# Optimization experiments

Measured on AMD Instinct MI355X. Metric: run time of the kernel, lower is better.

## Reference

```python
import math
import jax, jax.numpy as jnp
from jax import lax

D_MODEL = 1024
BATCH = 16
SEQ = 2048
DEPTH = 1
DEC_BATCH = 32
DEC_SEQ = 32
PAST_LEN = 4096

CHUNK = 64
Q_BLOCK = 128
DIFF_HEADS = 4
HEAD_DIM = 64
DIFF_WIDTH = DIFF_HEADS * 2 * HEAD_DIM
GMLP_GROUPS = 4
GMLP_CHUNK = 128
GMLP_GROUP_DIM = 128
GMLP_WIDTH = GMLP_GROUPS * GMLP_GROUP_DIM
MIX_WIDTH = DIFF_WIDTH + GMLP_WIDTH
IN_COLS = 3 * DIFF_WIDTH + 2 * GMLP_WIDTH
D_FF = 2816
N_MEM = 256
MEM_HEADS = 4
MEM_HEAD_DIM = D_MODEL // MEM_HEADS
LN_EPS = 1e-5
ALPHA = (2 * DEPTH) ** 0.25
BETA = (8 * DEPTH) ** -0.25


F32 = jnp.float32


def layer_norm(h, g, b):
    h32 = h.astype(F32)
    mu = jnp.mean(h32, axis=-1, keepdims=True)
    var = jnp.mean(jnp.square(h32 - mu), axis=-1, keepdims=True)
    return ((h32 - mu) * lax.rsqrt(var + LN_EPS) * g.astype(F32) + b.astype(F32)).astype(h.dtype)


def post_norm(x, h, g, b):
    return layer_norm(ALPHA * x + h, g, b)


def swiglu_half(x, w_gu, w_down):
    gate, up = jnp.split(x @ w_gu, 2, axis=-1)
    return 0.5 * ((jax.nn.silu(gate) * up) @ w_down)


def lambda_init_for(layer_idx):
    return 0.8 - 0.6 * math.exp(-0.3 * layer_idx)


def diff_lambda(lq1, lk1, lq2, lk2, lam_init):
    return (jnp.exp(jnp.sum(lq1.astype(F32) * lk1.astype(F32)))
            - jnp.exp(jnp.sum(lq2.astype(F32) * lk2.astype(F32))) + lam_init)


def alibi_slopes():
    return jnp.exp2(-8.0 * jnp.arange(1, DIFF_HEADS + 1, dtype=F32) / DIFF_HEADS)


def diff_attention(q, k, v, q_start, lam):
    B, T = q.shape[0], q.shape[1]
    S = k.shape[1]
    qb = min(Q_BLOCK, T)
    nb = T // qb
    k_pos = jnp.arange(S, dtype=jnp.int32)
    slopes = alibi_slopes()
    scale = HEAD_DIM ** -0.5

    def block(args):
        q_blk, start = args
        q_pos = start + jnp.arange(qb, dtype=jnp.int32)
        s = jnp.einsum('bqhmd,bkhmd->bhmqk', q_blk, k).astype(F32) * scale
        dist = jnp.abs(q_pos[:, None] - k_pos[None, :]).astype(F32)
        allowed = (k_pos[None, :] // CHUNK) <= (q_pos[:, None] // CHUNK)
        s = s - slopes[None, :, None, None, None] * dist[None, None, None]
        s = jnp.where(allowed, s, -jnp.inf)
        p = jax.nn.softmax(s, axis=-1)
        a = p[:, :, 0] - lam * p[:, :, 1]
        return jnp.einsum('bhqk,bkhe->bqhe', a.astype(v.dtype), v)

    q_blocks = jnp.moveaxis(q.reshape(B, nb, qb, DIFF_HEADS, 2, HEAD_DIM), 1, 0)
    starts = q_start + qb * jnp.arange(nb, dtype=jnp.int32)
    out = lax.map(block, (q_blocks, starts))
    return jnp.moveaxis(out, 0, 1).reshape(B, T, DIFF_HEADS, 2 * HEAD_DIM)


def spatial_gating(u, v, ln_g, ln_b, ws, bs):
    B, T, _ = u.shape
    n = min(T, GMLP_CHUNK)
    nc = T // n
    v = layer_norm(v, ln_g, ln_b)
    vg = v.reshape(B, nc, n, GMLP_GROUPS, GMLP_GROUP_DIM)
    w = ws[:, :n, :n] * jnp.tril(jnp.ones((n, n), ws.dtype))
    mixed = jnp.einsum('gts,bcsgd->bctgd', w, vg) + bs[:, :n].T[None, None, :, :, None]
    out = u * mixed.reshape(B, T, GMLP_WIDTH)
    return out, vg.reshape(B, T, GMLP_GROUPS, GMLP_GROUP_DIM)


def cross_attention(x, mem_k, mem_v, wq, wo):
    B, T, _ = x.shape
    q = (x @ wq).reshape(B, T, MEM_HEADS, MEM_HEAD_DIM)
    s = jnp.einsum('bthd,bmhd->bhtm', q, mem_k).astype(F32) * (MEM_HEAD_DIM ** -0.5)
    p = jax.nn.softmax(s, axis=-1)
    o = jnp.einsum('bhtm,bmhd->bthd', p.astype(mem_v.dtype), mem_v).reshape(B, T, D_MODEL)
    return o @ wo


def trunk_layer(x, k_past, v_past, mem_k, mem_v, layer_idx, p):
    B, T, _ = x.shape
    x = post_norm(x, swiglu_half(x, p['ffn1_w_gu'], p['ffn1_w_down']), p['ln1_g'], p['ln1_b'])

    z = x @ p['w_in']
    q, k, v, gu, gv = jnp.split(
        z, [DIFF_WIDTH, 2 * DIFF_WIDTH, 3 * DIFF_WIDTH, 3 * DIFF_WIDTH + GMLP_WIDTH], axis=-1)
    q = q.reshape(B, T, DIFF_HEADS, 2, HEAD_DIM)
    k = k.reshape(B, T, DIFF_HEADS, 2, HEAD_DIM)
    v = v.reshape(B, T, DIFF_HEADS, 2 * HEAD_DIM)
    if k_past is None:
        q_start, k_all, v_all = 0, k, v
    else:
        q_start = k_past.shape[1]
        k_all = jnp.concatenate([k_past, k], axis=1)
        v_all = jnp.concatenate([v_past, v], axis=1)

    lam_init = lambda_init_for(layer_idx)
    lam = diff_lambda(p['lambda_q1'], p['lambda_k1'], p['lambda_q2'], p['lambda_k2'], lam_init)
    a = diff_attention(q, k_all, v_all, q_start, lam)
    a32 = a.astype(F32)
    a32 = a32 * lax.rsqrt(jnp.mean(jnp.square(a32), axis=-1, keepdims=True) + LN_EPS)
    a = (a32 * p['subln_g'].astype(F32) * (1.0 - lam_init)).astype(x.dtype).reshape(B, T, DIFF_WIDTH)

    g_out, v_rows = spatial_gating(jax.nn.gelu(gu), jax.nn.gelu(gv), p['gmlp_ln_g'], p['gmlp_ln_b'],
                                   p['gmlp_ws'], p['gmlp_bs'])

    mix = jnp.concatenate([a, g_out], axis=-1) @ p['w_out']
    x = post_norm(x, mix, p['ln2_g'], p['ln2_b'])
    x = post_norm(x, cross_attention(x, mem_k, mem_v, p['cross_wq'], p['cross_wo']), p['ln3_g'], p['ln3_b'])
    x = post_norm(x, swiglu_half(x, p['ffn2_w_gu'], p['ffn2_w_down']), p['ln4_g'], p['ln4_b'])
    return x, k, v, v_rows


def setup_inputs(seed: int = 0) -> dict:
    key = jax.random.key(seed)
    ks = iter(jax.random.split(key, 48))

    def nrm(shape, scale):
        return jax.random.normal(next(ks), shape, F32) * scale

    def gain(shape):
        return 1.0 + nrm(shape, 0.01)

    L = DEPTH
    return {
        "x_prompt": nrm((BATCH, SEQ, D_MODEL), 1.0),
        "x_sample": nrm((DEC_BATCH, DEC_SEQ, D_MODEL), 1.0),
        "cache_k": nrm((L, DEC_BATCH, PAST_LEN, DIFF_HEADS, 2, HEAD_DIM), 1.0),
        "cache_v": nrm((L, DEC_BATCH, PAST_LEN, DIFF_HEADS, 2 * HEAD_DIM), 1.0),
        "cache_mem_k": nrm((L, DEC_BATCH, N_MEM, MEM_HEADS, MEM_HEAD_DIM), 1.0),
        "cache_mem_v": nrm((L, DEC_BATCH, N_MEM, MEM_HEADS, MEM_HEAD_DIM), 1.0),
        "mem_prompt": nrm((BATCH, N_MEM, D_MODEL), 1.0),
        "ffn1_w_gu": nrm((L, D_MODEL, 2 * D_FF), D_MODEL ** -0.5),
        "ffn1_w_down": nrm((L, D_FF, D_MODEL), BETA * D_FF ** -0.5),
        "ln1_g": gain((L, D_MODEL)),
        "ln1_b": nrm((L, D_MODEL), 0.01),
        "w_in": nrm((L, D_MODEL, IN_COLS), D_MODEL ** -0.5),
        "lambda_q1": nrm((L, HEAD_DIM), 0.1),
        "lambda_k1": nrm((L, HEAD_DIM), 0.1),
        "lambda_q2": nrm((L, HEAD_DIM), 0.1),
        "lambda_k2": nrm((L, HEAD_DIM), 0.1),
        "subln_g": gain((L, 2 * HEAD_DIM)),
        "gmlp_ln_g": gain((L, GMLP_WIDTH)),
        "gmlp_ln_b": nrm((L, GMLP_WIDTH), 0.01),
        "gmlp_ws": nrm((L, GMLP_GROUPS, GMLP_CHUNK, GMLP_CHUNK), 0.05),
        "gmlp_bs": gain((L, GMLP_GROUPS, GMLP_CHUNK)),
        "w_out": nrm((L, MIX_WIDTH, D_MODEL), BETA * MIX_WIDTH ** -0.5),
        "ln2_g": gain((L, D_MODEL)),
        "ln2_b": nrm((L, D_MODEL), 0.01),
        "cross_wq": nrm((L, D_MODEL, D_MODEL), D_MODEL ** -0.5),
        "cross_wk": nrm((L, D_MODEL, D_MODEL), D_MODEL ** -0.5),
        "cross_wv": nrm((L, D_MODEL, D_MODEL), D_MODEL ** -0.5),
        "cross_wo": nrm((L, D_MODEL, D_MODEL), BETA * D_MODEL ** -0.5),
        "ln3_g": gain((L, D_MODEL)),
        "ln3_b": nrm((L, D_MODEL), 0.01),
        "ffn2_w_gu": nrm((L, D_MODEL, 2 * D_FF), D_MODEL ** -0.5),
        "ffn2_w_down": nrm((L, D_FF, D_MODEL), BETA * D_FF ** -0.5),
        "ln4_g": gain((L, D_MODEL)),
        "ln4_b": nrm((L, D_MODEL), 0.01),
    }


def reference(x_prompt, x_sample, cache_k, cache_v, cache_mem_k, cache_mem_v, mem_prompt,
              ffn1_w_gu, ffn1_w_down, ln1_g, ln1_b, w_in, lambda_q1, lambda_k1, lambda_q2, lambda_k2,
              subln_g, gmlp_ln_g, gmlp_ln_b, gmlp_ws, gmlp_bs, w_out, ln2_g, ln2_b,
              cross_wq, cross_wk, cross_wv, cross_wo, ln3_g, ln3_b,
              ffn2_w_gu, ffn2_w_down, ln4_g, ln4_b):
    xp, xs = x_prompt, x_sample
    Bp = mem_prompt.shape[0]
    kp_l, vp_l, mkp_l, mvp_l, ks_l, vs_l, gvs_l = [], [], [], [], [], [], []
    for l in range(DEPTH):
        p = {
            'ffn1_w_gu': ffn1_w_gu[l], 'ffn1_w_down': ffn1_w_down[l], 'ln1_g': ln1_g[l], 'ln1_b': ln1_b[l],
            'w_in': w_in[l], 'lambda_q1': lambda_q1[l], 'lambda_k1': lambda_k1[l],
            'lambda_q2': lambda_q2[l], 'lambda_k2': lambda_k2[l], 'subln_g': subln_g[l],
            'gmlp_ln_g': gmlp_ln_g[l], 'gmlp_ln_b': gmlp_ln_b[l], 'gmlp_ws': gmlp_ws[l], 'gmlp_bs': gmlp_bs[l],
            'w_out': w_out[l], 'ln2_g': ln2_g[l], 'ln2_b': ln2_b[l],
            'cross_wq': cross_wq[l], 'cross_wo': cross_wo[l], 'ln3_g': ln3_g[l], 'ln3_b': ln3_b[l],
            'ffn2_w_gu': ffn2_w_gu[l], 'ffn2_w_down': ffn2_w_down[l], 'ln4_g': ln4_g[l], 'ln4_b': ln4_b[l],
        }
        mem_k = (mem_prompt @ cross_wk[l]).reshape(Bp, N_MEM, MEM_HEADS, MEM_HEAD_DIM)
        mem_v = (mem_prompt @ cross_wv[l]).reshape(Bp, N_MEM, MEM_HEADS, MEM_HEAD_DIM)
        xp, kp, vp, _ = trunk_layer(xp, None, None, mem_k, mem_v, l, p)
        xs, ks_new, vs_new, gv_new = trunk_layer(xs, cache_k[l], cache_v[l], cache_mem_k[l], cache_mem_v[l], l, p)
        kp_l.append(kp); vp_l.append(vp); mkp_l.append(mem_k); mvp_l.append(mem_v)
        ks_l.append(ks_new); vs_l.append(vs_new); gvs_l.append(gv_new)
    new_k_prompt = jnp.stack(kp_l)
    new_v_prompt = jnp.stack(vp_l)
    new_mem_k_prompt = jnp.stack(mkp_l)
    new_mem_v_prompt = jnp.stack(mvp_l)
    new_k_sample = jnp.stack(ks_l)
    new_v_sample = jnp.stack(vs_l)
    new_gmlp_v_sample = jnp.stack(gvs_l)
    return (xp, xs, new_k_prompt, new_v_prompt, new_mem_k_prompt, new_mem_v_prompt,
            new_k_sample, new_v_sample, new_gmlp_v_sample)
```

## Files before the change

### kernel.hip

```cpp
#include <hip/hip_runtime.h>
#include <hip/hip_cooperative_groups.h>
#include <cstdio>
#include <cstdint>
namespace cg = cooperative_groups;

#ifndef ONE_LAUNCH
#define ONE_LAUNCH 1
#endif

#define LAS __attribute__((address_space(3)))
#define GASP __attribute__((address_space(1)))
typedef unsigned short bf16_t;
typedef short bf16x8 __attribute__((ext_vector_type(8)));
typedef short s16x4 __attribute__((ext_vector_type(4)));
typedef short v4i16_t __attribute__((ext_vector_type(4)));
typedef float f32x2 __attribute__((ext_vector_type(2)));
typedef float f32x4 __attribute__((ext_vector_type(4)));
typedef float f32x16 __attribute__((ext_vector_type(16)));
typedef unsigned u32x2 __attribute__((ext_vector_type(2)));
typedef unsigned u32x4 __attribute__((ext_vector_type(4)));

constexpr int D = 1024, NP = 32768, NS = 1024, M = NP + NS, SEQ = 2048, PAST = 4096, DECS = 32;
constexpr int FF = 2816, INC = 2560;
constexpr float LN_EPS = 1e-5f, ALPHA = 1.189207115002721f, LOG2E = 1.4426950408889634f;
// ... 306 lines not shown
        if (ST) { row_stats_table(lds, ST, u.pm); ln_fold_fix<true>(acc, u, wr, wc, fr, fq, c1, c2, lds); }
        const int row0 = u.pm * BM + wr * 64 + fr, col0 = u.pn * BM + wc * 32 + 8 * fq;
#pragma unroll
        for (int ai = 0; ai < 2; ++ai)
#pragma unroll
            for (int m = 0; m < 4; ++m)
#pragma unroll
                for (int bj = 0; bj < 2; ++bj) { const f32x4 v0 = acc[ai][bj][m][0] * scale, v1 = acc[ai][bj][m][1] * scale;
                    u32x4 w; w.x = pk2(v0[0], v0[1]); w.y = pk2(v0[2], v0[3]); w.z = pk2(v1[0], v1[1]); w.w = pk2(v1[2], v1[3]);
                    *(GASP u32x4*)(O + (size_t)(row0 + ai * HALF + m * 16) * ldc + col0 + bj * HALF) = w; }
    }
};
struct EpiMem {
    static constexpr bool PERM = true;
    float* outk; float* outv; bf16_t* kb; bf16_t* vb;
    __device__ __forceinline__ void operator()(Acc& acc, const Unit& u, int wr, int wc, int fr, int fq, LAS unsigned char*) const {
        const int row0 = u.pm * BM + wr * 64 + fr; int colt = u.pn * BM; const bool isv = colt >= D; if (isv) colt -= D;
        float* of = isv ? outv : outk; bf16_t* ob = isv ? vb : kb;
        const int col0 = colt + wc * 32 + 8 * fq;
#pragma unroll
        for (int ai = 0; ai < 2; ++ai)
#pragma unroll
            for (int m = 0; m < 4; ++m)
#pragma unroll
                for (int bj = 0; bj < 2; ++bj) { const f32x4 v0 = acc[ai][bj][m][0], v1 = acc[ai][bj][m][1];
                    const size_t o = (size_t)(row0 + ai * HALF + m * 16) * D + col0 + bj * HALF;
                    *(GASP f32x4*)(of + o) = v0; *(GASP f32x4*)(of + o + 4) = v1;
                    u32x4 w; w.x = pk2(v0[0], v0[1]); w.y = pk2(v0[2], v0[3]); w.z = pk2(v1[0], v1[1]); w.w = pk2(v1[2], v1[3]);
                    *(GASP u32x4*)(ob + o) = w; }
    }
};
struct EpiIn {
    static constexpr bool PERM = true;
    bf16_t *qb, *kb, *vb, *ub; float* gvf; float* out; float qscale; const float* ST; const float* c1; const float* c2; float* gst;
    __device__ __forceinline__ void operator()(Acc& acc, const Unit& u, int wr, int wc, int fr, int fq, LAS unsigned char* lds) const {
        row_stats_table(lds, ST, u.pm); ln_fold_fix<true>(acc, u, wr, wc, fr, fq, c1, c2, lds);
        const int row0 = u.pm * BM + wr * 64 + fr; const int sec = u.pn >> 1; const int col0 = (u.pn & 1) * BM + wc * 32 + 8 * fq;
#pragma unroll
        for (int ai = 0; ai < 2; ++ai)
#pragma unroll
            for (int m = 0; m < 4; ++m) {
                const int row = row0 + ai * HALF + m * 16;
                float gs = 0.f, gq = 0.f;
#pragma unroll
                for (int bj = 0; bj < 2; ++bj) {
                    f32x4 v0 = acc[ai][bj][m][0], v1 = acc[ai][bj][m][1];
                    const size_t o = (size_t)row * 512 + col0 + bj * HALF;
                    if (sec == 0) { v0 = v0 * qscale; v1 = v1 * qscale; }
                    if (sec == 1) { float* of = (row < NP ? out + OUT_KP + (size_t)row * 512 : out + OUT_KS + (size_t)(row - NP) * 512) + col0 + bj * HALF; *(GASP f32x4*)of = v0; *(GASP f32x4*)(of + 4) = v1; }
                    if (sec == 2) { float* of = (row < NP ? out + OUT_VP + (size_t)row * 512 : out + OUT_VS + (size_t)(row - NP) * 512) + col0 + bj * HALF; *(GASP f32x4*)of = v0; *(GASP f32x4*)(of + 4) = v1; }
                    if (sec >= 3) {
#pragma unroll
                        for (int j = 0; j < 4; ++j) { v0[j] = gelu_f(v0[j]); v1[j] = gelu_f(v1[j]); }
                    }
                    if (sec == 4) { *(GASP f32x4*)(gvf + o) = v0; *(GASP f32x4*)(gvf + o + 4) = v1;
                        gs += ((v0[0] + v0[1]) + (v0[2] + v0[3])) + ((v1[0] + v1[1]) + (v1[2] + v1[3]));
                        gq += ((v0[0] * v0[0] + v0[1] * v0[1]) + (v0[2] * v0[2] + v0[3] * v0[3])) + ((v1[0] * v1[0] + v1[1] * v1[1]) + (v1[2] * v1[2] + v1[3] * v1[3])); }
                    else {
                        u32x4 w; w.x = pk2(v0[0], v0[1]); w.y = pk2(v0[2], v0[3]); w.z = pk2(v1[0], v1[1]); w.w = pk2(v1[2], v1[3]);
                        if (sec == 0) *(GASP u32x4*)(qb + o) = w; else if (sec == 1) *(GASP u32x4*)(kb + o) = w; else if (sec == 2) *(GASP u32x4*)(vb + o) = w; else *(GASP u32x4*)(ub + o) = w;
                    }
                }
                if (sec == 4) { gs += __shfl_xor(gs, 16); gs += __shfl_xor(gs, 32); gq += __shfl_xor(gq, 16); gq += __shfl_xor(gq, 32);
                    if (fq == 0) *(GASP f32x2*)(gst + (size_t)row * 16 + ((u.pn & 1) * 4 + wc) * 2) = (f32x2){gs, gq}; }
            }
    }
};

struct SplitKOrder {
    int S, Ks, G, c;
    __host__ __device__ bool next(int i, Unit& u) const {
        const int L = i * G + c; if (L >= 16 * S) return false;
        const int tile = L / S, ks = L - tile * S; u.pm = NP / BM + (tile >> 2); u.pn = tile & 3; u.kofs = ks * Ks; return true;
    }
};
struct EpiPartial {
    static constexpr bool PERM = false;
    float* slab; int Ks;
    __device__ __forceinline__ void operator()(Acc& acc, const Unit& u, int wr, int wc, int fr, int fq, LAS unsigned char*) const {
        float* base = slab + (size_t)(u.kofs / Ks) * NS * D; const int col0 = u.pn * BM + wc * 32 + 4 * fq;
#pragma unroll
        for (int ai = 0; ai < 2; ++ai)
#pragma unroll
            for (int m = 0; m < 4; ++m) { float* op = base + (size_t)(u.pm * BM - NP + ai * HALF + wr * 64 + m * 16 + fr) * D + col0;
#pragma unroll
                for (int bj = 0; bj < 2; ++bj)
#pragma unroll
                    for (int n = 0; n < 2; ++n) *(GASP f32x4*)(op + bj * HALF + n * 16) = acc[ai][bj][m][n]; }
// ... 9 lines not shown
      LAS float* t = tile + r * 65 + c8; t[0] = a[0]; t[1] = a[1]; t[2] = a[2]; t[3] = a[3]; t[4] = b[0]; t[5] = b[1]; t[6] = b[2]; t[7] = b[3]; }
    __syncthreads();
    { const int n = tid >> 3, k8 = (tid & 7) * 8; const LAS float* t = tile + k8 * 65 + n;
      float w[8];
#pragma unroll
      for (int i = 0; i < 8; ++i) w[i] = t[i * 65];
      int nn = n0 + n; if (gu) nn = (nn < FF) ? ((nn >> 7) * 256 + (nn & 127)) : (((nn - FF) >> 7) * 256 + 128 + ((nn - FF) & 127));
      float s2 = 0.f;
      if (gam) {
#pragma unroll
          for (int i = 0; i < 8; ++i) { s2 += bet[k0 + k8 + i] * w[i]; w[i] *= gam[k0 + k8 + i]; }
      }
      u32x4 o; o.x = pk2(w[0], w[1]); o.y = pk2(w[2], w[3]); o.z = pk2(w[4], w[5]); o.w = pk2(w[6], w[7]);
      *(GASP u32x4*)(WT + (size_t)nn * K + k0 + k8) = o;
      if (gam) {
          float s1 = ((__uint_as_float(o.x << 16) + __uint_as_float(o.x & 0xffff0000u)) + (__uint_as_float(o.y << 16) + __uint_as_float(o.y & 0xffff0000u)))
                   + ((__uint_as_float(o.z << 16) + __uint_as_float(o.z & 0xffff0000u)) + (__uint_as_float(o.w << 16) + __uint_as_float(o.w & 0xffff0000u)));
          s1 += __shfl_xor(s1, 1); s1 += __shfl_xor(s1, 2); s1 += __shfl_xor(s1, 4);
          s2 += __shfl_xor(s2, 1); s2 += __shfl_xor(s2, 2); s2 += __shfl_xor(s2, 4);
          if ((tid & 7) == 0) { c1p[(size_t)kb * NC12 + nn] = s1; c2p[(size_t)kb * NC12 + nn] = s2; }
      } }
    __syncthreads();
}
__device__ __forceinline__ void cvt_rows(const float* src, bf16_t* dst, size_t n8, size_t gtid, size_t gn) {
    for (size_t i = gtid; i < n8; i += gn) { const f32x4 a = *(const GASP f32x4*)(src + 8 * i), b = *(const GASP f32x4*)(src + 8 * i + 4);
        u32x4 o; o.x = pk2(a[0], a[1]); o.y = pk2(a[2], a[3]); o.z = pk2(b[0], b[1]); o.w = pk2(b[2], b[3]); *(GASP u32x4*)(dst + 8 * i) = o; }
}
__device__ __forceinline__ void phase_prep(const Params& p, LAS unsigned char* lds) {
    unsigned char* ws = p.ws; const int G = gridDim.x, bx = blockIdx.x;
    if (bx == 0 && threadIdx.x < 64) ((unsigned*)(ws + O_CTR))[threadIdx.x] = 0u;
    LAS float* tile = (LAS float*)lds;
    constexpr int I_GU = 16 * 88, I_DN = 44 * 16, I_IN = 16 * 40, I_SQ = 16 * 16;
    constexpr int NIT = 2 * I_GU + 2 * I_DN + I_IN + 5 * I_SQ;
    const size_t gtid = (size_t)bx * 512 + threadIdx.x, gn = (size_t)G * 512;
#define PREP_CVT() do { \
        cvt_rows(p.in[0], (bf16_t*)(ws + O_XB), (size_t)NP * D / 8, gtid, gn); \
        cvt_rows(p.in[1], (bf16_t*)(ws + O_XB) + (size_t)NP * D, (size_t)NS * D / 8, gtid, gn); \
        cvt_rows(p.in[6], (bf16_t*)(ws + O_MEMB), (size_t)4096 * D / 8, gtid, gn); \
    } while (0)
    if (bx & 1) PREP_CVT();
    for (int it = bx; it < NIT; it += G) {
        int r = it;
        if (r < I_GU) { transpose_item(p.in[7], D, 2 * FF, (bf16_t*)(ws + O_WGU1), r, 1, tile); continue; } r -= I_GU;
        if (r < I_GU) { transpose_item(p.in[30], D, 2 * FF, (bf16_t*)(ws + O_WGU2), r, 1, tile, p.in[28], p.in[29], (float*)(ws + O_C1P) + C_GU2, (float*)(ws + O_C2P) + C_GU2); continue; } r -= I_GU;
        if (r < I_DN) { transpose_item(p.in[8], FF, D, (bf16_t*)(ws + O_WDN1), r, 0, tile); continue; } r -= I_DN;
        if (r < I_DN) { transpose_item(p.in[31], FF, D, (bf16_t*)(ws + O_WDN2), r, 0, tile); continue; } r -= I_DN;
        if (r < I_IN) { transpose_item(p.in[11], D, INC, (bf16_t*)(ws + O_WIN), r, 0, tile, p.in[9], p.in[10], (float*)(ws + O_C1P) + C_IN, (float*)(ws + O_C2P) + C_IN); continue; } r -= I_IN;
        if (r < I_SQ) { transpose_item(p.in[21], D, D, (bf16_t*)(ws + O_WOUT), r, 0, tile); continue; } r -= I_SQ;
        if (r < I_SQ) { transpose_item(p.in[24], D, D, (bf16_t*)(ws + O_WQ), r, 0, tile, p.in[22], p.in[23], (float*)(ws + O_C1P) + C_Q, (float*)(ws + O_C2P) + C_Q); continue; } r -= I_SQ;
        if (r < I_SQ) { transpose_item(p.in[25], D, D, (bf16_t*)(ws + O_WKV), r, 0, tile); continue; } r -= I_SQ;
        if (r < I_SQ) { transpose_item(p.in[26], D, D, (bf16_t*)(ws + O_WKV) + (size_t)D * D, r, 0, tile); continue; } r -= I_SQ;
        transpose_item(p.in[27], D, D, (bf16_t*)(ws + O_WO), r, 0, tile);
    }
    if (!(bx & 1)) PREP_CVT();
#undef PREP_CVT
    for (size_t i = gtid; i < 4 * 128 * 128 / 2; i += gn) { const int e = (int)i * 2, t = (e >> 7) & 127, s = e & 127;
        const float a = s <= t ? p.in[19][e] : 0.f, b = (s + 1) <= t ? p.in[19][e + 1] : 0.f; ((unsigned*)(ws + O_WSB))[i] = pk2(a, b); }
}

__device__ __forceinline__ void phase_ln(const bf16_t* src, float* dstf, bf16_t* dstb, const float* gam, const float* bet) {
    const int lane = threadIdx.x & 63, gw = blockIdx.x * 8 + (threadIdx.x >> 6), NGW = gridDim.x * 8;
    f32x4 gg[4], bb[4];
#pragma unroll
    for (int j = 0; j < 4; ++j) { gg[j] = ((const GASP f32x4*)gam)[64 * j + lane]; bb[j] = ((const GASP f32x4*)bet)[64 * j + lane]; }
    for (int row = gw; row < M; row += NGW) {
        const GASP u32x2* xr = (const GASP u32x2*)(src + (size_t)row * D) + lane;
        u32x2 raw[4];
#pragma unroll
        for (int j = 0; j < 4; ++j) raw[j] = xr[64 * j];
        f32x4 v[4]; float s = 0.f;
#pragma unroll
        for (int j = 0; j < 4; ++j) { v[j] = (f32x4){__uint_as_float(raw[j].x << 16), __uint_as_float(raw[j].x & 0xffff0000u), __uint_as_float(raw[j].y << 16), __uint_as_float(raw[j].y & 0xffff0000u)};
            s += (v[j][0] + v[j][1]) + (v[j][2] + v[j][3]); }
        const float mean = wave_sum(s) * (1.f / D); float s2 = 0.f;
#pragma unroll
        for (int j = 0; j < 4; ++j) { v[j] = v[j] - mean; s2 += (v[j][0] * v[j][0] + v[j][1] * v[j][1]) + (v[j][2] * v[j][2] + v[j][3] * v[j][3]); }
        const float rstd = 1.f / sqrtf(wave_sum(s2) * (1.f / D) + LN_EPS);
#pragma unroll
        for (int j = 0; j < 4; ++j) {
            const f32x4 y = v[j] * rstd * gg[j] + bb[j];
            ((GASP f32x4*)(dstf + (size_t)row * D))[64 * j + lane] = y;
            if (dstb) { u32x2 w; w.x = pk2(y[0], y[1]); w.y = pk2(y[2], y[3]); ((GASP u32x2*)(dstb + (size_t)row * D))[64 * j + lane] = w; }
        }
    }
}

__device__ __forceinline__ s16x4 vtr(const LAS unsigned char* p) { return __builtin_bit_cast(s16x4, __builtin_amdgcn_ds_read_tr16_b64_v4i16((LAS v4i16_t*)p)); }
__device__ __forceinline__ bf16x8 cat8(s16x4 lo, s16x4 hi) { return (bf16x8){lo[0], lo[1], lo[2], lo[3], hi[0], hi[1], hi[2], hi[3]}; }
// ... 164 lines not shown
        LAS float* X = (LAS float*)L + sub * 4096;
        if (map == 1) {
#pragma unroll
            for (int eb = 0; eb < 4; ++eb)
#pragma unroll
                for (int rg = 0; rg < 16; ++rg) X[(eb * 32 + (rg & 3) + 8 * (rg >> 2) + 4 * hi) * 32 + r] = OT[eb][rg] * inv;
        }
        __syncthreads();
        if (map == 0) {
            float ss = 0.f;
#pragma unroll
            for (int eb = 0; eb < 4; ++eb)
#pragma unroll
                for (int rg = 0; rg < 16; ++rg) { const float o = OT[eb][rg] * inv - lam * X[(eb * 32 + (rg & 3) + 8 * (rg >> 2) + 4 * hi) * 32 + r]; OT[eb][rg] = o; ss += o * o; }
            ss += __shfl_xor(ss, 32);
            const float rms = 0.8f / sqrtf(ss * (1.f / 128.f) + LN_EPS);
            const float* sg = p.in[16];
            bf16_t* op = (bf16_t*)(ws + O_MIX) + (size_t)(rowq0 + r) * D + h * 128 + 4 * hi;
#pragma unroll
            for (int eb = 0; eb < 4; ++eb)
#pragma unroll
                for (int g4 = 0; g4 < 4; ++g4) { const int e0 = eb * 32 + 8 * g4; const f32x4 gv = *(const GASP f32x4*)(sg + e0 + 4 * hi);
                    u32x2 w; w.x = pk2(OT[eb][4 * g4] * rms * gv[0], OT[eb][4 * g4 + 1] * rms * gv[1]); w.y = pk2(OT[eb][4 * g4 + 2] * rms * gv[2], OT[eb][4 * g4 + 3] * rms * gv[3]);
                    *(GASP u32x2*)(op + e0) = w; }
        }
        __syncthreads();
    }
}

__device__ __forceinline__ void gate_unit(const Params& p, LAS unsigned char* L, int row0, int n, int g, int sample_b) {
    unsigned char* ws = p.ws;
    int tid = threadIdx.x; asm volatile("" : "+v"(tid));
    const int lane = tid & 63, r = lane & 31, hi = lane >> 5, wid = __builtin_amdgcn_readfirstlane(tid >> 6);
    const float* GVF = (const float*)(ws + O_GVF); const float* GST = (const float*)(ws + O_GST); const bf16_t* UB = (const bf16_t*)(ws + O_UB); const bf16_t* WSB = (const bf16_t*)(ws + O_WSB);
    const float* lng = p.in[17]; const float* lnb = p.in[18]; const float* bs = p.in[20];
    const int tb = wid & 3, dh = wid >> 2;
    const bool active = tb * 32 < n;
    const int nks = active ? min((tb + 1) * 2, n / 16) : 0;
    const int t = tid >> 2, ch = tid & 3; const bool ldr = t < n;
    f32x4 xv[8], sp[4];
    if (ldr) { const float* src = GVF + (size_t)(row0 + t) * 512 + g * 128 + ch * 32; const GASP f32x4* sq = (const GASP f32x4*)(GST + (size_t)(row0 + t) * 16);
#pragma unroll
        for (int i = 0; i < 8; ++i) xv[i] = *(const GASP f32x4*)(src + 4 * i);
#pragma unroll
        for (int i = 0; i < 4; ++i) sp[i] = sq[i]; }
    bf16x8 wf[8];
    { const bf16_t* wp = WSB + (size_t)(g * 128 + tb * 32 + r) * 128 + 8 * hi;
#pragma unroll
      for (int ks = 0; ks < 8; ++ks) if (ks < nks) wf[ks] = *(const GASP bf16x8*)(wp + ks * 16); }
    const int te = tb * 32 + r;
    u32x2 uu[8]; float bias = 0.f;
    if (active) { const bf16_t* up = UB + (size_t)(row0 + te) * 512 + g * 128 + dh * 64 + 4 * hi; bias = bs[g * 128 + te];
#pragma unroll
        for (int i = 0; i < 8; ++i) uu[i] = *(const GASP u32x2*)(up + (i >> 2) * 32 + 8 * (i & 3)); }
    if (ldr) {
        float s = 0.f, q = 0.f;
#pragma unroll
        for (int i = 0; i < 4; ++i) { s += sp[i][0] + sp[i][2]; q += sp[i][1] + sp[i][3]; }
        const float mean = s * (1.f / 512.f), rstd = 1.f / sqrtf(q * (1.f / 512.f) - mean * mean + LN_EPS);
        const float* gp = lng + g * 128 + ch * 32; const float* bp = lnb + g * 128 + ch * 32;
#pragma unroll
        for (int i = 0; i < 4; ++i) {
            const f32x4 ya = (xv[2 * i] - mean) * rstd * *(const GASP f32x4*)(gp + 8 * i) + *(const GASP f32x4*)(bp + 8 * i);
            const f32x4 yc = (xv[2 * i + 1] - mean) * rstd * *(const GASP f32x4*)(gp + 8 * i + 4) + *(const GASP f32x4*)(bp + 8 * i + 4);
            u32x4 w; w.x = pk2(ya[0], ya[1]); w.y = pk2(ya[2], ya[3]); w.z = pk2(yc[0], yc[1]); w.w = pk2(yc[2], yc[3]);
            *(LAS u32x4*)(L + t * DA_VRS + ch * 64 + i * 16) = w;
            if (sample_b >= 0) { float* o = p.out + OUT_GV + (size_t)(sample_b * 32 + t) * 512 + g * 128 + ch * 32 + 8 * i; *(GASP f32x4*)o = ya; *(GASP f32x4*)(o + 4) = yc; }
        }
    }
    __syncthreads();
    if (active) {
        const int i16 = lane & 15;
        const int vlane_off = (8 * hi + (i16 >> 2)) * DA_VRS + (16 * ((lane >> 4) & 1) + 4 * (i16 & 3)) * 2 + dh * 128;
        f32x16 OT[2];
#pragma unroll
        for (int e = 0; e < 2; ++e)
// ... 96 lines not shown
    for (int ks = 0; ks < S; ++ks) { const GASP f32x4* sp = (const GASP f32x4*)(slab + ((size_t)ks * NS + gw) * D) + lane;
#pragma unroll
        for (int j = 0; j < 4; ++j) acc[j] = acc[j] + sp[64 * j]; }
    float mu = 0.f, rstd = 1.f;
    if (STp) { const GASP f32x4* sp = (const GASP f32x4*)(STp + (size_t)row * 32); float s = 0.f, q = 0.f;
#pragma unroll
        for (int i = 0; i < 8; ++i) { const f32x4 v = sp[i]; s += v[0] + v[2]; q += v[1] + v[3]; }
        mu = s * (1.f / D); rstd = 1.f / sqrtf(q * (1.f / D) - mu * mu + LN_EPS); }
    if (MODE == 0) {
        const GASP f32x4* rp = (const GASP f32x4*)(res + (size_t)row * D) + lane;
        float s = 0.f, q = 0.f;
#pragma unroll
        for (int j = 0; j < 4; ++j) { f32x4 r;
            if (resb) { const u32x2 w = ((const GASP u32x2*)(resb + (size_t)row * D))[64 * j + lane];
                r = (f32x4){__uint_as_float(w.x << 16), __uint_as_float(w.x & 0xffff0000u), __uint_as_float(w.y << 16), __uint_as_float(w.y & 0xffff0000u)}; }
            else r = rp[64 * j];
            if (STp) r = (r - mu) * rstd * ((const GASP f32x4*)gam)[64 * j + lane] + ((const GASP f32x4*)bet)[64 * j + lane];
            const f32x4 o = r * ALPHA + acc[j] * scale;
            if (out) ((GASP f32x4*)(out + (size_t)row * D))[64 * j + lane] = o;
            if (ob) { u32x2 w; w.x = pk2(o[0], o[1]); w.y = pk2(o[2], o[3]); ((GASP u32x2*)(ob + (size_t)row * D))[64 * j + lane] = w; }
            s += (o[0] + o[1]) + (o[2] + o[3]); q += (o[0] * o[0] + o[1] * o[1]) + (o[2] * o[2] + o[3] * o[3]); }
        if (STn) { s = wave_sum(s); q = wave_sum(q);
            if (lane < 16) *(GASP f32x2*)(STn + (size_t)row * 32 + 2 * lane) = lane == 0 ? (f32x2){s, q} : (f32x2){0.f, 0.f}; }
    } else {
#pragma unroll
        for (int j = 0; j < 4; ++j) { const f32x4 y = ((acc[j] - ((const GASP f32x4*)c1)[64 * j + lane] * mu) * rstd + ((const GASP f32x4*)c2)[64 * j + lane]) * scale;
            u32x2 w; w.x = pk2(y[0], y[1]); w.y = pk2(y[2], y[3]); ((GASP u32x2*)(ob + (size_t)row * D))[64 * j + lane] = w; }
    }
}

__device__ __forceinline__ int queue_next(unsigned* ctr, LAS unsigned char* lds) {
    volatile LAS unsigned* w = (volatile LAS unsigned*)(lds + LDS_CTL);
    if (threadIdx.x == 0) w[0] = atomicAdd(ctr, 1u);
    __syncthreads();
    const int u = (int)w[0];
    __syncthreads();
    return u;
}

#define XB_TMO      128
#define XB_XCNT(j)  (256  + 64 * (j))
#define XB_XSUB(j)  (1280 + 64 * (j))
#define XB_XGEN(j)  (2304 + 64 * (j))
#define XB_TOP      3328
#define XB_TOPGEN   3392
#define XCD_BAR_WORDS 3456
#define XB_SPIN_CAP (1u << 18)
__device__ __forceinline__ unsigned xb_ld(unsigned* p)              { return __hip_atomic_load(p, __ATOMIC_RELAXED, __HIP_MEMORY_SCOPE_AGENT); }
__device__ __forceinline__ unsigned xb_add(unsigned* p, unsigned v) { return __hip_atomic_fetch_add(p, v, __ATOMIC_RELAXED, __HIP_MEMORY_SCOPE_AGENT); }
__device__ __forceinline__ unsigned xb_xcc_id() { return (unsigned)__builtin_amdgcn_s_getreg((3 << 11) | 20) & 0xFu; }
#define XB_SPIN(cond, bar) do { unsigned _sp = 0; while (cond) { __builtin_amdgcn_s_sleep(1); \
    if ((++_sp & 255u) == 0u) { if (xb_ld(&(bar)[XB_TMO])) break; if (_sp > XB_SPIN_CAP) { atomicAdd(&(bar)[XB_TMO], 1u); break; } } } } while (0)
struct XcdBarrier { unsigned* bar; unsigned x; volatile LAS unsigned* st; };
__device__ __forceinline__ XcdBarrier xcd_barrier_post(unsigned* bar, volatile LAS unsigned* st) {
    XcdBarrier b; b.bar = bar; b.x = xb_xcc_id(); b.st = st;
    if (threadIdx.x == 0) (void)xb_add(&bar[XB_XCNT(b.x)], 1u);
    return b;
}
__device__ __forceinline__ void xcd_barrier_complete(unsigned* bar, unsigned x, unsigned& nloc, unsigned& nx) {
    const unsigned G = gridDim.x * gridDim.y * gridDim.z;
    unsigned sum, cnt, mine, sp = 0u;
    for (;;) {
        sum = 0u; cnt = 0u; mine = 0u;
#pragma unroll
        for (unsigned j = 0; j < 16; ++j) { const unsigned c = xb_ld(&bar[XB_XCNT(j)]); sum += c; cnt += (c > 0u) ? 1u : 0u; mine = (j == x) ? c : mine; }
        if (sum == G) break;
// ... 41 lines not shown
    extern __shared__ __attribute__((aligned(16))) unsigned char lds_raw[];
    LAS unsigned char* lds = (LAS unsigned char*)lds_raw;
    cg::grid_group grid = cg::this_grid();
    unsigned char* ws = p.ws;
    const int G = gridDim.x, bx = blockIdx.x;
    bf16_t* XB = (bf16_t*)(ws + O_XB); float* XF = (float*)(ws + O_XF); bf16_t* ACT = (bf16_t*)(ws + O_ACT);
    const int ph_lo = p.ph_lo, ph_hi = p.ph_hi;
    volatile LAS unsigned* stw = (volatile LAS unsigned*)(lds + LDS_CTL + 16);
    if (threadIdx.x < 2) stw[threadIdx.x] = 0u;
    __syncthreads();
    const XcdBarrier bar = xcd_barrier_post((unsigned*)(ws + O_BAR), stw);
    if (ph_lo < 0) grid.sync();
    {
        {
#define CASE(k) if (PH_ON(k) && ph_lo <= (k) && (k) < ph_hi)
#define SEAM(k) if (ph_lo <= (k) && (k) < ph_hi && ph_hi - ph_lo > 1) xcd_barrier(bar);
        for (int rep0 = 0; rep0 <= REP0; ++rep0) { CASE(0) phase_prep(p, lds); if (rep0 < REP0) grid.sync(); } SEAM(0)
        CASE(1) {
            { const int col = bx * 512 + threadIdx.x;
              if (col < NC12) { float s1 = 0.f, s2 = 0.f;
                  for (int kb = 0; kb < 16; ++kb) { s1 += ((const float*)(ws + O_C1P))[(size_t)kb * NC12 + col]; s2 += ((const float*)(ws + O_C2P))[(size_t)kb * NC12 + col]; }
                  ((float*)(ws + O_C1))[col] = s1; ((float*)(ws + O_C2))[col] = s2; } }
            { pg8::Gemm g{XB, (const bf16_t*)(ws + O_WGU1), M, 2 * FF, D, D}; pg8::StaticOrder S; S.init(M, 2 * FF, G, bx); pg8::EpiSwiGLU E{ACT, nullptr, nullptr, nullptr};
              pg8::gemm_phase<pg8::EpiSwiGLU, pg8::StaticOrder, true, true>(lds, g, S, E); }
            { const int off = (((M / 256) * (2 * FF / 256)) % G) & ~7; pg8::Gemm g{(const bf16_t*)(ws + O_MEMB), (const bf16_t*)(ws + O_WKV), 4096, 2 * D, D, D}; pg8::StaticOrder S; S.init(4096, 2 * D, G, (bx - off + G) % G);
              pg8::EpiMem E{p.out + OUT_MK, p.out + OUT_MV, (bf16_t*)(ws + O_MKB), (bf16_t*)(ws + O_MVB)};
              pg8::gemm_phase<pg8::EpiMem, pg8::StaticOrder, true, true>(lds, g, S, E); }
        } SEAM(1)
        CASE(2) { pg8::Gemm g{ACT, (const bf16_t*)(ws + O_WDN1), NP, D, FF, FF}; pg8::StaticOrder S; S.init(NP, D, G, bx); pg8::EpiResid E{nullptr, nullptr, M, nullptr, 0.5f, nullptr, nullptr, nullptr, XB, (float*)(ws + O_ST1), XB};
            pg8::gemm_phase<pg8::EpiResid, pg8::StaticOrder, true, true>(lds, g, S, E);
            { pg8::Gemm gs{ACT, (const bf16_t*)(ws + O_WDN1), M, D, 256, FF}; pg8::SplitKOrder SS{11, 256, G, bx}; pg8::EpiPartial EP{(float*)(ws + O_SLAB), 256}; pg8::gemm_phase<pg8::EpiPartial, pg8::SplitKOrder, true, true>(lds, gs, SS, EP); } } SEAM(2)
        CASE(3) sample_reduce<0>((const float*)(ws + O_SLAB), 11, nullptr, nullptr, 0.5f, nullptr, nullptr, nullptr, XB, (float*)(ws + O_ST1), nullptr, nullptr, XB); SEAM(3)
        CASE(4) { pg8::Gemm g{XB, (const bf16_t*)(ws + O_WIN), M, INC, D, D}; pg8::StaticOrder S; S.init(M, INC, G, bx);
            pg8::EpiIn E{(bf16_t*)(ws + O_QB), (bf16_t*)(ws + O_KB), (bf16_t*)(ws + O_VB), (bf16_t*)(ws + O_UB), (float*)(ws + O_GVF), p.out, 0.125f * LOG2E, (const float*)(ws + O_ST1), (const float*)(ws + O_C1) + C_IN, (const float*)(ws + O_C2) + C_IN, (float*)(ws + O_GST)};
            pg8::gemm_phase<pg8::EpiIn, pg8::StaticOrder, true, true>(lds, g, S, E); } SEAM(4)
        for (int rep5 = 0; rep5 <= REP5; ++rep5)
        CASE(5) {
            float lam;
            { const int lane = threadIdx.x & 63; const float a = wave_sum(p.in[12][lane] * p.in[13][lane]), c = wave_sum(p.in[14][lane] * p.in[15][lane]); lam = expf(a) - expf(c) + 0.2f; }
            unsigned* ctr = (unsigned*)(ws + O_CTR) + 4 * rep5;
            constexpr int NU_S = 128, NU_P = 1024, NU_G = (256 + 32) * 4;
            for (;;) {
                int u = queue_next(ctr, lds);
                if (u >= NU_S + NU_P + NU_G) break;
                const int parts = rep5 == REP5 ? 7 : REP5_PARTS;
                if (u < NU_S) { if (parts & 1) diff_unit<true>(p, lds, u >> 2, u & 3, 0, lam); continue; } u -= NU_S;
                if (u < NU_P) { const int qi = 15 - (u >> 6), bh = u & 63; if (rep5 == REP5) diff_unit<false>(p, lds, bh >> 2, bh & 3, qi, lam); else if (parts & 2) diff_unit<false, EXPER5>(p, lds, bh >> 2, bh & 3, qi, lam); continue; } u -= NU_P;
                if (parts & 4) { const int bc = u >> 2, g = u & 3; if (bc < 256) gate_unit(p, lds, bc * 128, 128, g, -1); else gate_unit(p, lds, NP + (bc - 256) * 32, 32, g, bc - 256); }
            }
            if (rep5 < REP5) grid.sync();
        } SEAM(5)
        CASE(6) { pg8::Gemm g{(const bf16_t*)(ws + O_MIX), (const bf16_t*)(ws + O_WOUT), NP, D, D, D}; pg8::StaticOrder S; S.init(NP, D, G, bx);
            pg8::EpiResid E{nullptr, nullptr, M, nullptr, 1.f, (const float*)(ws + O_ST1), p.in[9], p.in[10], XB, (float*)(ws + O_ST2), XB};
            pg8::gemm_phase<pg8::EpiResid, pg8::StaticOrder, true, true>(lds, g, S, E);
            { pg8::Gemm gs{(const bf16_t*)(ws + O_MIX), (const bf16_t*)(ws + O_WOUT), M, D, 256, D}; pg8::SplitKOrder SS{4, 256, G, bx}; pg8::EpiPartial EP{(float*)(ws + O_SLAB), 256}; pg8::gemm_phase<pg8::EpiPartial, pg8::SplitKOrder, true, true>(lds, gs, SS, EP); }
            { const int nb = 16 * 4 < G ? 16 * 4 : 0; if (bx >= nb) cvt_rows(p.in[4], (bf16_t*)(ws + O_MKB) + (size_t)4096 * D, (size_t)8192 * D / 8, (size_t)(bx - nb) * 512 + threadIdx.x, (size_t)(G - nb) * 512); } } SEAM(6)
        CASE(7) sample_reduce<0>((const float*)(ws + O_SLAB), 4, nullptr, nullptr, 1.f, (const float*)(ws + O_ST1), p.in[9], p.in[10], XB, (float*)(ws + O_ST2), nullptr, nullptr, XB); SEAM(7)
        CASE(8) { pg8::Gemm g{XB, (const bf16_t*)(ws + O_WQ), NP, D, D, D}; pg8::StaticOrder S; S.init(NP, D, G, bx); pg8::EpiBf16 E{(bf16_t*)(ws + O_QC), D, 0.0625f * LOG2E, (const float*)(ws + O_ST2), (const float*)(ws + O_C1) + C_Q, (const float*)(ws + O_C2) + C_Q};
            pg8::gemm_phase<pg8::EpiBf16, pg8::StaticOrder, true, true>(lds, g, S, E);
            { pg8::Gemm gs{XB, (const bf16_t*)(ws + O_WQ), M, D, 256, D}; pg8::SplitKOrder SS{4, 256, G, bx}; pg8::EpiPartial EP{(float*)(ws + O_SLAB), 256}; pg8::gemm_phase<pg8::EpiPartial, pg8::SplitKOrder, true, true>(lds, gs, SS, EP); }
            { const int nb = 16 * 4 < G ? 16 * 4 : 0; if (bx >= nb) cvt_rows(p.in[5], (bf16_t*)(ws + O_MVB) + (size_t)4096 * D, (size_t)8192 * D / 8, (size_t)(bx - nb) * 512 + threadIdx.x, (size_t)(G - nb) * 512); } } SEAM(8)
        CASE(15) sample_reduce<1>((const float*)(ws + O_SLAB), 4, nullptr, nullptr, 0.0625f * LOG2E, (const float*)(ws + O_ST2), nullptr, nullptr, (bf16_t*)(ws + O_QC), nullptr, (const float*)(ws + O_C1) + C_Q, (const float*)(ws + O_C2) + C_Q); SEAM(15)
        for (int rep9 = 0; rep9 <= REP9; ++rep9)
        CASE(9) {
            unsigned* ctr = (unsigned*)(ws + O_CTR) + 16 + 4 * rep9;
            constexpr int NU_P = 16 * 4 * 16, NU_S = 32 * 4;
            for (;;) {
                int u = queue_next(ctr, lds);
                if (u >= NU_P + NU_S) break;
                if (u < NU_P) cross_unit(p, lds, u >> 6, (u >> 4) & 3, u & 15);
                else { u -= NU_P; cross_unit(p, lds, 16 + (u >> 2), u & 3, 0); }
            }
            if (rep9 < REP9) grid.sync();
        } SEAM(9)
        CASE(10) { pg8::Gemm g{(const bf16_t*)(ws + O_OC), (const bf16_t*)(ws + O_WO), NP, D, D, D}; pg8::StaticOrder S; S.init(NP, D, G, bx);
            pg8::EpiResid E{nullptr, nullptr, M, nullptr, 1.f, (const float*)(ws + O_ST2), p.in[22], p.in[23], XB, (float*)(ws + O_ST3), XB};
            pg8::gemm_phase<pg8::EpiResid, pg8::StaticOrder, true, true>(lds, g, S, E);
            { pg8::Gemm gs{(const bf16_t*)(ws + O_OC), (const bf16_t*)(ws + O_WO), M, D, 256, D}; pg8::SplitKOrder SS{4, 256, G, bx}; pg8::EpiPartial EP{(float*)(ws + O_SLAB), 256}; pg8::gemm_phase<pg8::EpiPartial, pg8::SplitKOrder, true, true>(lds, gs, SS, EP); } } SEAM(10)
        CASE(11) sample_reduce<0>((const float*)(ws + O_SLAB), 4, nullptr, nullptr, 1.f, (const float*)(ws + O_ST2), p.in[22], p.in[23], XB, (float*)(ws + O_ST3), nullptr, nullptr, XB); SEAM(11)
        for (int rep12 = 0; rep12 <= REP12; ++rep12)
        CASE(12) { pg8::Gemm g{XB, (const bf16_t*)(ws + O_WGU2), M, 2 * FF, D, D}; pg8::StaticOrder S; S.init(M, 2 * FF, G, bx);
            pg8::EpiSwiGLU E{ACT, (const float*)(ws + O_ST3), (const float*)(ws + O_C1) + C_GU2, (const float*)(ws + O_C2) + C_GU2};
            pg8::gemm_phase<pg8::EpiSwiGLU, pg8::StaticOrder, true, true>(lds, g, S, E); if (rep12 < REP12) grid.sync(); } SEAM(12)
        CASE(13) { pg8::Gemm g{ACT, (const bf16_t*)(ws + O_WDN2), NP, D, FF, FF}; pg8::StaticOrder S; S.init(NP, D, G, bx);
            pg8::EpiResid E{nullptr, nullptr, M, nullptr, 0.5f, (const float*)(ws + O_ST3), p.in[28], p.in[29], XB, nullptr, XB};
            pg8::gemm_phase<pg8::EpiResid, pg8::StaticOrder, true, true>(lds, g, S, E);
            { pg8::Gemm gs{ACT, (const bf16_t*)(ws + O_WDN2), M, D, 256, FF}; pg8::SplitKOrder SS{11, 256, G, bx}; pg8::EpiPartial EP{(float*)(ws + O_SLAB), 256}; pg8::gemm_phase<pg8::EpiPartial, pg8::SplitKOrder, true, true>(lds, gs, SS, EP); } } SEAM(13)
        CASE(16) sample_reduce<0>((const float*)(ws + O_SLAB), 11, nullptr, nullptr, 0.5f, (const float*)(ws + O_ST3), p.in[28], p.in[29], XB, nullptr, nullptr, nullptr, XB); SEAM(16)
        CASE(14) phase_ln(XB, p.out + OUT_Y, nullptr, p.in[32], p.in[33]);
        }
    }
}

extern "C" void kernel_launch(void* const* d_in, const int* in_sizes, int n_in, void* d_out, int out_size, void* d_ws, size_t ws_size, hipStream_t stream) {
    static int grid = 0;
    if (grid == 0) {
        if (n_in != 34 || ws_size < O_END) { fprintf(stderr, "kernel_launch: unexpected problem (n_in %d, ws %zu < %zu)\n", n_in, ws_size, (size_t)O_END); grid = -1; return; }
        int dev = 0, cus = 0, per_cu = 0;
        hipGetDevice(&dev);
        hipDeviceGetAttribute(&cus, hipDeviceAttributeMultiprocessorCount, dev);
        if (hipFuncSetAttribute((const void*)mega, hipFuncAttributeMaxDynamicSharedMemorySize, LDS_BYTES) != hipSuccess) { fprintf(stderr, "kernel_launch: hipFuncSetAttribute failed\n"); grid = -1; return; }
        if (hipOccupancyMaxActiveBlocksPerMultiprocessor(&per_cu, (const void*)mega, 512, LDS_BYTES) != hipSuccess || per_cu < 1) { fprintf(stderr, "kernel_launch: occupancy query says %d\n", per_cu); per_cu = 1; }
        (void)hipGetLastError();
        grid = cus * 1;
// ... 17 lines not shown
```

Before: 2.213 ms.

## Store gMLP v in bf16, prefetch queue tickets, drop experiment gating, simplify prep order

The gMLP v activations written by the input-projection epilogue and read by the gate unit are stored as bf16 instead of fp32, which halves that intermediate's traffic at the cost of extra rounding before the spatial gating. The work-queue loops in the attention/gating and cross-attention phases now fetch the next ticket with an atomic before processing the current unit, hiding atomic latency behind the unit's work. The REP5 part-mask experiment gating is removed, so every unit always runs. In the prep phase, the input fp32-to-bf16 conversion now runs after the weight transposes for all blocks, instead of alternating before or after by block parity.

Result: no change. 2.204 ms (median of 2 runs) (-0.4%).

```diff
diff --git a/kernel.hip b/kernel.hip
--- a/kernel.hip
+++ b/kernel.hip
@@ -362,7 +362,7 @@
 };
 struct EpiIn {
     static constexpr bool PERM = true;
-    bf16_t *qb, *kb, *vb, *ub; float* gvf; float* out; float qscale; const float* ST; const float* c1; const float* c2; float* gst;
+    bf16_t *qb, *kb, *vb, *ub; bf16_t* gvf; float* out; float qscale; const float* ST; const float* c1; const float* c2; float* gst;
     __device__ __forceinline__ void operator()(Acc& acc, const Unit& u, int wr, int wc, int fr, int fq, LAS unsigned char* lds) const {
         row_stats_table(lds, ST, u.pm); ln_fold_fix<true>(acc, u, wr, wc, fr, fq, c1, c2, lds);
         const int row0 = u.pm * BM + wr * 64 + fr; const int sec = u.pn >> 1; const int col0 = (u.pn & 1) * BM + wc * 32 + 8 * fq;
@@ -383,7 +383,7 @@
 #pragma unroll
                         for (int j = 0; j < 4; ++j) { v0[j] = gelu_f(v0[j]); v1[j] = gelu_f(v1[j]); }
                     }
-                    if (sec == 4) { *(GASP f32x4*)(gvf + o) = v0; *(GASP f32x4*)(gvf + o + 4) = v1;
+                    if (sec == 4) { { u32x4 w; w.x = pk2(v0[0], v0[1]); w.y = pk2(v0[2], v0[3]); w.z = pk2(v1[0], v1[1]); w.w = pk2(v1[2], v1[3]); *(GASP u32x4*)(gvf + o) = w; }
                         gs += ((v0[0] + v0[1]) + (v0[2] + v0[3])) + ((v1[0] + v1[1]) + (v1[2] + v1[3]));
                         gq += ((v0[0] * v0[0] + v0[1] * v0[1]) + (v0[2] * v0[2] + v0[3] * v0[3])) + ((v1[0] * v1[0] + v1[1] * v1[1]) + (v1[2] * v1[2] + v1[3] * v1[3])); }
                     else {
@@ -459,13 +459,6 @@
     LAS float* tile = (LAS float*)lds;
     constexpr int I_GU = 16 * 88, I_DN = 44 * 16, I_IN = 16 * 40, I_SQ = 16 * 16;
     constexpr int NIT = 2 * I_GU + 2 * I_DN + I_IN + 5 * I_SQ;
-    const size_t gtid = (size_t)bx * 512 + threadIdx.x, gn = (size_t)G * 512;
-#define PREP_CVT() do { \
-        cvt_rows(p.in[0], (bf16_t*)(ws + O_XB), (size_t)NP * D / 8, gtid, gn); \
-        cvt_rows(p.in[1], (bf16_t*)(ws + O_XB) + (size_t)NP * D, (size_t)NS * D / 8, gtid, gn); \
-        cvt_rows(p.in[6], (bf16_t*)(ws + O_MEMB), (size_t)4096 * D / 8, gtid, gn); \
-    } while (0)
-    if (bx & 1) PREP_CVT();
     for (int it = bx; it < NIT; it += G) {
         int r = it;
         if (r < I_GU) { transpose_item(p.in[7], D, 2 * FF, (bf16_t*)(ws + O_WGU1), r, 1, tile); continue; } r -= I_GU;
@@ -479,8 +472,10 @@
         if (r < I_SQ) { transpose_item(p.in[26], D, D, (bf16_t*)(ws + O_WKV) + (size_t)D * D, r, 0, tile); continue; } r -= I_SQ;
         transpose_item(p.in[27], D, D, (bf16_t*)(ws + O_WO), r, 0, tile);
     }
-    if (!(bx & 1)) PREP_CVT();
-#undef PREP_CVT
+    const size_t gtid = (size_t)bx * 512 + threadIdx.x, gn = (size_t)G * 512;
+    cvt_rows(p.in[0], (bf16_t*)(ws + O_XB), (size_t)NP * D / 8, gtid, gn);
+    cvt_rows(p.in[1], (bf16_t*)(ws + O_XB) + (size_t)NP * D, (size_t)NS * D / 8, gtid, gn);
+    cvt_rows(p.in[6], (bf16_t*)(ws + O_MEMB), (size_t)4096 * D / 8, gtid, gn);
     for (size_t i = gtid; i < 4 * 128 * 128 / 2; i += gn) { const int e = (int)i * 2, t = (e >> 7) & 127, s = e & 127;
         const float a = s <= t ? p.in[19][e] : 0.f, b = (s + 1) <= t ? p.in[19][e + 1] : 0.f; ((unsigned*)(ws + O_WSB))[i] = pk2(a, b); }
 }
@@ -711,16 +706,20 @@
     unsigned char* ws = p.ws;
     int tid = threadIdx.x; asm volatile("" : "+v"(tid));
     const int lane = tid & 63, r = lane & 31, hi = lane >> 5, wid = __builtin_amdgcn_readfirstlane(tid >> 6);
-    const float* GVF = (const float*)(ws + O_GVF); const float* GST = (const float*)(ws + O_GST); const bf16_t* UB = (const bf16_t*)(ws + O_UB); const bf16_t* WSB = (const bf16_t*)(ws + O_WSB);
+    const bf16_t* GVF = (const bf16_t*)(ws + O_GVF); const float* GST = (const float*)(ws + O_GST); const bf16_t* UB = (const bf16_t*)(ws + O_UB); const bf16_t* WSB = (const bf16_t*)(ws + O_WSB);
     const float* lng = p.in[17]; const float* lnb = p.in[18]; const float* bs = p.in[20];
     const int tb = wid & 3, dh = wid >> 2;
     const bool active = tb * 32 < n;
     const int nks = active ? min((tb + 1) * 2, n / 16) : 0;
     const int t = tid >> 2, ch = tid & 3; const bool ldr = t < n;
     f32x4 xv[8], sp[4];
-    if (ldr) { const float* src = GVF + (size_t)(row0 + t) * 512 + g * 128 + ch * 32; const GASP f32x4* sq = (const GASP f32x4*)(GST + (size_t)(row0 + t) * 16);
-#pragma unroll
-        for (int i = 0; i < 8; ++i) xv[i] = *(const GASP f32x4*)(src + 4 * i);
+    if (ldr) { const bf16_t* src = GVF + (size_t)(row0 + t) * 512 + g * 128 + ch * 32; const GASP f32x4* sq = (const GASP f32x4*)(GST + (size_t)(row0 + t) * 16);
+        u32x4 rawv[4];
+#pragma unroll
+        for (int i = 0; i < 4; ++i) rawv[i] = *(const GASP u32x4*)(src + 8 * i);
+#pragma unroll
+        for (int i = 0; i < 4; ++i) { xv[2 * i] = (f32x4){__uint_as_float(rawv[i].x << 16), __uint_as_float(rawv[i].x & 0xffff0000u), __uint_as_float(rawv[i].y << 16), __uint_as_float(rawv[i].y & 0xffff0000u)};
+            xv[2 * i + 1] = (f32x4){__uint_as_float(rawv[i].z << 16), __uint_as_float(rawv[i].z & 0xffff0000u), __uint_as_float(rawv[i].w << 16), __uint_as_float(rawv[i].w & 0xffff0000u)}; }
 #pragma unroll
         for (int i = 0; i < 4; ++i) sp[i] = sq[i]; }
     bf16x8 wf[8];
@@ -883,6 +882,15 @@
 __device__ __forceinline__ int queue_next(unsigned* ctr, LAS unsigned char* lds) {
     volatile LAS unsigned* w = (volatile LAS unsigned*)(lds + LDS_CTL);
     if (threadIdx.x == 0) w[0] = atomicAdd(ctr, 1u);
+    __syncthreads();
+    const int u = (int)w[0];
+    __syncthreads();
+    return u;
+}
+
+__device__ __forceinline__ int queue_pass(unsigned nxt, LAS unsigned char* lds) {
+    volatile LAS unsigned* w = (volatile LAS unsigned*)(lds + LDS_CTL);
+    if (threadIdx.x == 0) w[0] = nxt;
     __syncthreads();
     const int u = (int)w[0];
     __syncthreads();
@@ -990,7 +998,7 @@
             { pg8::Gemm gs{ACT, (const bf16_t*)(ws + O_WDN1), M, D, 256, FF}; pg8::SplitKOrder SS{11, 256, G, bx}; pg8::EpiPartial EP{(float*)(ws + O_SLAB), 256}; pg8::gemm_phase<pg8::EpiPartial, pg8::SplitKOrder, true, true>(lds, gs, SS, EP); } } SEAM(2)
         CASE(3) sample_reduce<0>((const float*)(ws + O_SLAB), 11, nullptr, nullptr, 0.5f, nullptr, nullptr, nullptr, XB, (float*)(ws + O_ST1), nullptr, nullptr, XB); SEAM(3)
         CASE(4) { pg8::Gemm g{XB, (const bf16_t*)(ws + O_WIN), M, INC, D, D}; pg8::StaticOrder S; S.init(M, INC, G, bx);
-            pg8::EpiIn E{(bf16_t*)(ws + O_QB), (bf16_t*)(ws + O_KB), (bf16_t*)(ws + O_VB), (bf16_t*)(ws + O_UB), (float*)(ws + O_GVF), p.out, 0.125f * LOG2E, (const float*)(ws + O_ST1), (const float*)(ws + O_C1) + C_IN, (const float*)(ws + O_C2) + C_IN, (float*)(ws + O_GST)};
+            pg8::EpiIn E{(bf16_t*)(ws + O_QB), (bf16_t*)(ws + O_KB), (bf16_t*)(ws + O_VB), (bf16_t*)(ws + O_UB), (bf16_t*)(ws + O_GVF), p.out, 0.125f * LOG2E, (const float*)(ws + O_ST1), (const float*)(ws + O_C1) + C_IN, (const float*)(ws + O_C2) + C_IN, (float*)(ws + O_GST)};
             pg8::gemm_phase<pg8::EpiIn, pg8::StaticOrder, true, true>(lds, g, S, E); } SEAM(4)
         for (int rep5 = 0; rep5 <= REP5; ++rep5)
         CASE(5) {
@@ -998,13 +1006,14 @@
             { const int lane = threadIdx.x & 63; const float a = wave_sum(p.in[12][lane] * p.in[13][lane]), c = wave_sum(p.in[14][lane] * p.in[15][lane]); lam = expf(a) - expf(c) + 0.2f; }
             unsigned* ctr = (unsigned*)(ws + O_CTR) + 4 * rep5;
             constexpr int NU_S = 128, NU_P = 1024, NU_G = (256 + 32) * 4;
-            for (;;) {
-                int u = queue_next(ctr, lds);
+            for (int u0 = queue_next(ctr, lds);;) {
+                int u = u0;
                 if (u >= NU_S + NU_P + NU_G) break;
-                const int parts = rep5 == REP5 ? 7 : REP5_PARTS;
-                if (u < NU_S) { if (parts & 1) diff_unit<true>(p, lds, u >> 2, u & 3, 0, lam); continue; } u -= NU_S;
-                if (u < NU_P) { const int qi = 15 - (u >> 6), bh = u & 63; if (rep5 == REP5) diff_unit<false>(p, lds, bh >> 2, bh & 3, qi, lam); else if (parts & 2) diff_unit<false, EXPER5>(p, lds, bh >> 2, bh & 3, qi, lam); continue; } u -= NU_P;
-                if (parts & 4) { const int bc = u >> 2, g = u & 3; if (bc < 256) gate_unit(p, lds, bc * 128, 128, g, -1); else gate_unit(p, lds, NP + (bc - 256) * 32, 32, g, bc - 256); }
+                unsigned nxt = 0u; if (threadIdx.x == 0) nxt = atomicAdd(ctr, 1u);
+                if (u < NU_S) diff_unit<true>(p, lds, u >> 2, u & 3, 0, lam);
+                else if (u < NU_S + NU_P) { u -= NU_S; const int qi = 15 - (u >> 6), bh = u & 63; diff_unit<false>(p, lds, bh >> 2, bh & 3, qi, lam); }
+                else { u -= NU_S + NU_P; const int bc = u >> 2, g = u & 3; if (bc < 256) gate_unit(p, lds, bc * 128, 128, g, -1); else gate_unit(p, lds, NP + (bc - 256) * 32, 32, g, bc - 256); }
+                u0 = queue_pass(nxt, lds);
             }
             if (rep5 < REP5) grid.sync();
         } SEAM(5)
@@ -1023,11 +1032,13 @@
         CASE(9) {
             unsigned* ctr = (unsigned*)(ws + O_CTR) + 16 + 4 * rep9;
             constexpr int NU_P = 16 * 4 * 16, NU_S = 32 * 4;
-            for (;;) {
-                int u = queue_next(ctr, lds);
+            for (int u0 = queue_next(ctr, lds);;) {
+                int u = u0;
                 if (u >= NU_P + NU_S) break;
+                unsigned nxt = 0u; if (threadIdx.x == 0) nxt = atomicAdd(ctr, 1u);
                 if (u < NU_P) cross_unit(p, lds, u >> 6, (u >> 4) & 3, u & 15);
                 else { u -= NU_P; cross_unit(p, lds, 16 + (u >> 2), u & 3, 0); }
+                u0 = queue_pass(nxt, lds);
             }
             if (rep9 < REP9) grid.sync();
         } SEAM(9)
```
